# Kernel optimization log

Hardware: AMD Instinct MI355X
Metric: run time of the kernel (lower is better)

Reference implementation:

```python
"""Two-layer hybrid streaming-encoder trunk (chunk-causal), Hymba-style parallel head groups.

Each layer:
  h  = RMSNorm_pre(x)
  z  = h @ w_in                     # one combined projection, columns partitioned:
                                    # [q | k | v] for chunked attention, [u] for multi-scale pooling
  a  = chunked attention with learned clipped relative-position bias (own chunk + 8 previous chunks)
  p  = multi-scale trailing-mean pooling (windows 2/4/8/16 per channel group) minus token,
       per-group linear map, per-channel scale
  x  = x + RMSNorm_post(concat(a, p) @ w_o)
  h  = RMSNorm_pre(x)
  y  = (gelu(dwconv3_causal(h @ w_up)[:F]) * dwconv3_causal(h @ w_up)[F:]) @ w_down
  x  = x + RMSNorm_post(y)

Inputs: x (BATCH, SEQ, D_MODEL) float32 plus per-layer parameters stacked on a leading DEPTH axis.
Output: (BATCH, SEQ, D_MODEL).
"""
import math
import jax, jax.numpy as jnp
from jax import lax
import numpy as np

D_MODEL = 2048
BATCH = 2
SEQ = 16384
DEPTH = 2

CHUNK = 64
LEFT_CHUNKS = 8
BAND = LEFT_CHUNKS + 1

MIX_WIDTH = D_MODEL
ATTN_WIDTH = MIX_WIDTH // 2
POOL_WIDTH = MIX_WIDTH - ATTN_WIDTH
HEAD_DIM = 128
N_HEADS = ATTN_WIDTH // HEAD_DIM
REL_CLIP = 128
POOL_WINDOWS = (2, 4, 8, 16)
N_POOL_GROUPS = len(POOL_WINDOWS)
POOL_GROUP = POOL_WIDTH // N_POOL_GROUPS
IN_WIDTH = 3 * ATTN_WIDTH + POOL_WIDTH

D_FF = 5632
CONV_WIDTH = 3
NORM_EPS = 1e-6


def rms_norm(x, g):
    xf = x.astype(jnp.float32)
    y = xf * lax.rsqrt(jnp.mean(xf * xf, axis=-1, keepdims=True) + NORM_EPS)
    return (y * g.astype(jnp.float32)).astype(x.dtype)


def _band_bias_index():
    q_pos = np.arange(CHUNK) + LEFT_CHUNKS * CHUNK
    k_pos = np.arange(BAND * CHUNK)
    rel = np.clip(q_pos[:, None] - k_pos[None, :], -REL_CLIP, REL_CLIP)
    return (rel + REL_CLIP).astype(np.int32)


def chunked_attention(q, k, v, rel_bias):
    """q, k, v: (B, S, H, Dh); rel_bias: (H, 2*REL_CLIP+1). Returns (B, S, H, Dh)."""
    B, S, H, Dh = q.shape
    N = S // CHUNK
    qc = q.reshape(B, N, CHUNK, H, Dh)
    pad = ((0, 0), (LEFT_CHUNKS * CHUNK, 0), (0, 0), (0, 0))
    kc = jnp.pad(k, pad).reshape(B, N + LEFT_CHUNKS, CHUNK, H, Dh)
    vc = jnp.pad(v, pad).reshape(B, N + LEFT_CHUNKS, CHUNK, H, Dh)
    scale = 1.0 / math.sqrt(Dh)
    scores = jnp.concatenate(
        [jnp.einsum('bnqhd,bnkhd->bnhqk', qc, kc[:, j:j + N],
                    preferred_element_type=jnp.float32) for j in range(BAND)],
        axis=-1) * scale
    bias = rel_bias.astype(jnp.float32)[:, _band_bias_index()]
    scores = scores + bias[None, None]
    key_chunk = np.repeat(np.arange(BAND), CHUNK)
    valid = (jnp.arange(N)[:, None] + key_chunk[None, :]) >= LEFT_CHUNKS
    scores = jnp.where(valid[None, :, None, None, :], scores, jnp.float32(-1e30))
    probs = jax.nn.softmax(scores, axis=-1).astype(v.dtype)
    out = 0.0
    for j in range(BAND):
        out = out + jnp.einsum('bnhqk,bnkhd->bnqhd',
                               probs[..., j * CHUNK:(j + 1) * CHUNK], vc[:, j:j + N])
    return out.reshape(B, S, H, Dh)


def multiscale_pool(u, pool_w, pool_scale):
    """u: (B, S, POOL_WIDTH). Trailing-window means (cumulative-sum form) minus token,
    per-group linear map, per-channel scale. Returns (B, S, POOL_WIDTH)."""
    B, S, _ = u.shape
    uf = u.astype(jnp.float32)
    cs = jnp.cumsum(uf, axis=1)
    pos_count = jnp.arange(1, S + 1, dtype=jnp.float32)
    groups = []
    for g, w in enumerate(POOL_WINDOWS):
        sl = slice(g * POOL_GROUP, (g + 1) * POOL_GROUP)
        csg = cs[..., sl]
        shifted = jnp.pad(csg, ((0, 0), (w, 0), (0, 0)))[:, :S]
        count = jnp.minimum(pos_count, jnp.float32(w))[None, :, None]
        groups.append((csg - shifted) / count - uf[..., sl])
    pooled = jnp.stack(groups, axis=2).astype(u.dtype)
    mixed = jnp.einsum('bsgc,gcd->bsgd', pooled, pool_w).reshape(B, S, POOL_WIDTH)
    return mixed * pool_scale


def causal_dwconv(u, conv_w, conv_b):
    """u: (B, S, C); conv_w: (CONV_WIDTH, C); left-padded depthwise convolution."""
    S = u.shape[1]
    up = jnp.pad(u, ((0, 0), (CONV_WIDTH - 1, 0), (0, 0)))
    out = conv_b
    for t in range(CONV_WIDTH):
        out = out + up[:, t:t + S] * conv_w[t]
    return out


def setup_inputs(seed: int = 0) -> dict:
    key = jax.random.key(seed)
    ks = jax.random.split(key, 16)
    f32 = jnp.float32
    nrm = lambda k, shape, s: jax.random.normal(k, shape, f32) * s
    gain = lambda k, n: 1.0 + 0.02 * jax.random.normal(k, (DEPTH, n), f32)
    return {
        "x": nrm(ks[0], (BATCH, SEQ, D_MODEL), 1.0),
        "pre_mix_g": gain(ks[1], D_MODEL),
        "w_in": nrm(ks[2], (DEPTH, D_MODEL, IN_WIDTH), D_MODEL ** -0.5),
        "rel_bias": nrm(ks[3], (DEPTH, N_HEADS, 2 * REL_CLIP + 1), 0.1),
        "pool_w": nrm(ks[4], (DEPTH, N_POOL_GROUPS, POOL_GROUP, POOL_GROUP), POOL_GROUP ** -0.5),
        "pool_scale": gain(ks[5], POOL_WIDTH),
        "w_o": nrm(ks[6], (DEPTH, MIX_WIDTH, D_MODEL), MIX_WIDTH ** -0.5),
        "post_mix_g": gain(ks[7], D_MODEL),
        "pre_ffn_g": gain(ks[8], D_MODEL),
        "w_up": nrm(ks[9], (DEPTH, D_MODEL, 2 * D_FF), D_MODEL ** -0.5),
        "conv_w": nrm(ks[10], (DEPTH, CONV_WIDTH, 2 * D_FF), CONV_WIDTH ** -0.5),
        "conv_b": nrm(ks[11], (DEPTH, 2 * D_FF), 0.01),
        "w_down": nrm(ks[12], (DEPTH, D_FF, D_MODEL), D_FF ** -0.5),
        "post_ffn_g": gain(ks[13], D_MODEL),
    }


def reference(x, pre_mix_g, w_in, rel_bias, pool_w, pool_scale, w_o, post_mix_g,
              pre_ffn_g, w_up, conv_w, conv_b, w_down, post_ffn_g):
    B, S, _ = x.shape
    for l in range(DEPTH):
        h = rms_norm(x, pre_mix_g[l])
        z = h @ w_in[l]
        q = z[..., :ATTN_WIDTH].reshape(B, S, N_HEADS, HEAD_DIM)
        k = z[..., ATTN_WIDTH:2 * ATTN_WIDTH].reshape(B, S, N_HEADS, HEAD_DIM)
        v = z[..., 2 * ATTN_WIDTH:3 * ATTN_WIDTH].reshape(B, S, N_HEADS, HEAD_DIM)
        u = z[..., 3 * ATTN_WIDTH:]
        a = chunked_attention(q, k, v, rel_bias[l]).reshape(B, S, ATTN_WIDTH)
        p = multiscale_pool(u, pool_w[l], pool_scale[l])
        m = jnp.concatenate([a, p], axis=-1) @ w_o[l]
        x = x + rms_norm(m, post_mix_g[l])
        h = rms_norm(x, pre_ffn_g[l])
        up = causal_dwconv(h @ w_up[l], conv_w[l], conv_b[l])
        y = (jax.nn.gelu(up[..., :D_FF], approximate=True) * up[..., D_FF:]) @ w_down[l]
        x = x + rms_norm(y, post_ffn_g[l])
    return x
```

## Files before the change

### kernel.hip

```cpp
#include <hip/hip_runtime.h>
#include <hip/hip_cooperative_groups.h>
#include <cstdio>
#include <cstdint>
namespace cg = cooperative_groups;

#ifndef MK_COOP
#define MK_COOP 1
#endif

#define LAS __attribute__((address_space(3)))
typedef unsigned short bf16_t;
typedef short bf16x8 __attribute__((ext_vector_type(8)));
typedef float f32x4 __attribute__((ext_vector_type(4)));
typedef float f32x2 __attribute__((ext_vector_type(2)));
typedef unsigned u32x4 __attribute__((ext_vector_type(4)));
typedef unsigned u32x2 __attribute__((ext_vector_type(2)));

constexpr int BATCH = 2, SEQ = 16384, T = BATCH * SEQ, DM = 2048, DEPTH = 2;
constexpr int NH = 8, HD = 128, AW = 1024, PWD = 1024, FF = 5632, FF2 = 11264, INW = 4096, NQKU = 3072;
constexpr int NREL = 257;
constexpr float NORM_EPS = 1e-6f;
constexpr float LOG2E = 1.4426950408889634f;

__device__ __forceinline__ unsigned cvt_pk_bf16(float lo, float hi) { unsigned r; asm volatile("v_cvt_pk_bf16_f32 %0, %1, %2" : "=v"(r) : "v"(lo), "v"(hi)); return r; }
__device__ __forceinline__ float bf_lo(unsigned w) { return __uint_as_float(w << 16); }
__device__ __forceinline__ float bf_hi(unsigned w) { return __uint_as_float(w & 0xffff0000u); }

namespace pg8 {
constexpr int BM = 256, BK = 64, HALF = 128, HTB = HALF * BK * 2, STAGE_BYTES = 8 * HTB, NXCD = 8, WGM = 8;

__host__ __device__ __forceinline__ int lds_byte(int r, int c) { const int st = (r >> 4) * 2 + (c >> 5), rr = r & 15, cc = c & 31, ob = rr * 64 + cc * 2; return st * 1024 + (ob ^ (((ob >> 9) & 1) << 5)); }
__host__ __device__ __forceinline__ void stage_rc(int b, int& R, int& C) { const int st = b / 1024, sb = b % 1024, swz = sb ^ (((sb >> 9) & 1) << 5); R = (st >> 1) * 16 + swz / 64; C = (st & 1) * 32 + (swz % 64) / 2; }
__host__ __device__ __forceinline__ int perm32(int rho) { const int n = rho >> 4, i = rho & 15; return 8 * (i >> 2) + 4 * n + (i & 3); }

struct Unit { int pm, pn; };
struct Gemm { const bf16_t* A; const bf16_t* Bt; int K, lda, ldb, a_col_per_pn; };

struct StaticOrder {
    int nM, nN, nwg, G, c;
    __host__ __device__ void init(int M, int N, int G_, int c_) { nM = M / BM; nN = N / BM; nwg = nM * nN; G = G_; c = c_; }
    __host__ __device__ bool next(int i, Unit& u) const {
        const long L = (long)i * G + c; if (L >= nwg) return false;
        int wgid = (int)L; { const int q = nwg / NXCD, r = nwg % NXCD, xcd = wgid % NXCD, off = wgid / NXCD; wgid = (xcd < r ? xcd * (q + 1) : r * (q + 1) + (xcd - r) * q) + off; }
        const int nig = WGM * nN, gid = wgid / nig, fm = gid * WGM, gsz = (nM - fm) < WGM ? (nM - fm) : WGM;
        u.pm = fm + ((wgid % nig) % gsz); u.pn = (wgid % nig) / gsz; return true;
    }
};

struct EpiStore {
    static constexpr bool PERM = true;
    bf16_t* O; int ldc; int col_off; const float* colscale;
    __device__ __forceinline__ void operator()(const f32x4 (&acc)[2][2][4][2], const Unit& u, int wr, int wc, int fr, int fq) const {
        const int row0 = u.pm * BM + wr * 64 + fr; const int col0 = u.pn * BM + wc * 32 + 8 * fq;
        f32x4 sv[2][2];
#pragma unroll
        for (int bj = 0; bj < 2; ++bj)
#pragma unroll
            for (int n = 0; n < 2; ++n) sv[bj][n] = colscale ? *(const f32x4*)(colscale + col0 + bj * HALF + 4 * n) : (f32x4){1.f, 1.f, 1.f, 1.f};
#pragma unroll
        for (int ai = 0; ai < 2; ++ai)
#pragma unroll
            for (int m = 0; m < 4; ++m) { bf16_t* rowp = O + (size_t)(row0 + ai * HALF + m * 16) * ldc + col_off + col0;
#pragma unroll
                for (int bj = 0; bj < 2; ++bj) { f32x4 v0 = acc[ai][bj][m][0] * sv[bj][0], v1 = acc[ai][bj][m][1] * sv[bj][1];
                    u32x4 w; w.x = cvt_pk_bf16(v0[0], v0[1]); w.y = cvt_pk_bf16(v0[2], v0[3]); w.z = cvt_pk_bf16(v1[0], v1[1]); w.w = cvt_pk_bf16(v1[2], v1[3]);
                    *(u32x4*)(rowp + bj * HALF) = w; } }
    }
};

#define DPPF(old, src, ctrl) __builtin_bit_cast(float, __builtin_amdgcn_update_dpp(__builtin_bit_cast(int, (float)(old)), __builtin_bit_cast(int, (float)(src)), (ctrl), 0xf, 0xf, false))
__device__ __forceinline__ float gelu_tanh(float x) {
    const float u = x * (1.0f + 0.044715f * x * x);
    const float e = __builtin_amdgcn_exp2f(-2.3022081985f * u);
    return x * __builtin_amdgcn_rcpf(1.0f + e);
}
struct EpiUpConv {
    static constexpr bool PERM = true;
    bf16_t* G; const float* cw; const float* cb; float* halo; LAS unsigned char* xl;
    __device__ __forceinline__ void operator()(const f32x4 (&acc)[2][2][4][2], const Unit& u, int wr, int wc, int fr, int fq) const {
        LAS f32x4* X = (LAS f32x4*)xl;
        const int colg = u.pn * 128 + wc * 32 + 8 * fq;
        if (fr >= 14) {
#pragma unroll
            for (int ai = 0; ai < 2; ++ai)
#pragma unroll
                for (int bj = 0; bj < 2; ++bj)
#pragma unroll
                    for (int n = 0; n < 2; ++n) X[(((((ai * 2 + wr) * 4 + wc) * 2 + bj) * 2 + n) * 2 + (fr - 14)) * 4 + fq] = acc[ai][bj][3][n];
            if (wr == 1) {
#pragma unroll
                for (int bj = 0; bj < 2; ++bj)
#pragma unroll
                    for (int n = 0; n < 2; ++n) *(f32x4*)(halo + ((size_t)u.pm * 4 + 2 + (fr - 14)) * FF2 + bj * FF + colg + 4 * n) = acc[1][bj][3][n];
            }
        }
        if (wr == 0 && fr < 2) {
#pragma unroll
            for (int bj = 0; bj < 2; ++bj)
#pragma unroll
                for (int n = 0; n < 2; ++n) *(f32x4*)(halo + ((size_t)u.pm * 4 + fr) * FF2 + bj * FF + colg + 4 * n) = acc[0][bj][0][n];
        }
        asm volatile("s_waitcnt lgkmcnt(0)" ::: "memory"); __builtin_amdgcn_s_barrier(); asm volatile("" ::: "memory");
#pragma unroll
        for (int n = 0; n < 2; ++n) {
            f32x4 w0[2], w1[2], w2[2], bb[2];
#pragma unroll
            for (int bj = 0; bj < 2; ++bj) { const int oc = bj * FF + colg + 4 * n;
                w0[bj] = *(const f32x4*)(cw + oc); w1[bj] = *(const f32x4*)(cw + FF2 + oc); w2[bj] = *(const f32x4*)(cw + 2 * FF2 + oc); bb[bj] = *(const f32x4*)(cb + oc); }
#pragma unroll
            for (int ai = 0; ai < 2; ++ai) {
                const int seg = ai * 2 + wr;
                f32x4 vp[2];
#pragma unroll
                for (int bj = 0; bj < 2; ++bj) { vp[bj] = (f32x4){0.f, 0.f, 0.f, 0.f};
                    if (seg > 0 && fr >= 14) vp[bj] = X[((((((seg - 1) * 4 + wc) * 2 + bj) * 2 + n) * 2 + (fr - 14)) * 4) + fq]; }
#pragma unroll
                for (int m = 0; m < 4; ++m) {
                    f32x4 cv[2];
#pragma unroll
                    for (int bj = 0; bj < 2; ++bj) { const f32x4 cur = acc[ai][bj][m][n]; const f32x4 prv = (m == 0) ? vp[bj] : acc[ai][bj][m == 0 ? 0 : m - 1][n];
#pragma unroll
                        for (int j = 0; j < 4; ++j) { const float t1 = DPPF(0.f, prv[j], 0x121), p1 = DPPF(t1, cur[j], 0x111); const float t2 = DPPF(0.f, prv[j], 0x122), p2 = DPPF(t2, cur[j], 0x112);
                            cv[bj][j] = bb[bj][j] + w0[bj][j] * p2 + w1[bj][j] * p1 + w2[bj][j] * cur[j]; } }
                    f32x4 o;
#pragma unroll
                    for (int j = 0; j < 4; ++j) o[j] = gelu_tanh(cv[0][j]) * cv[1][j];
                    u32x2 w; w.x = cvt_pk_bf16(o[0], o[1]); w.y = cvt_pk_bf16(o[2], o[3]);
                    *(u32x2*)(G + (size_t)(u.pm * BM + ai * HALF + wr * 64 + m * 16 + fr) * FF + colg + 4 * n) = w;
                }
            }
        }
    }
};

template <class Epi, class Sched, bool ALIGN_EPI = false>
__device__ __forceinline__ void gemm_phase(LAS unsigned char* lds, const Gemm g, const Sched& S, const Epi& E) {
    int tid_ = threadIdx.x; asm volatile("" : "+v"(tid_));
    const int tid = tid_, wid = __builtin_amdgcn_readfirstlane(tid >> 6), lane = tid & 63, wr = wid >> 2, wc = wid & 3, fr = lane & 15, fq = lane >> 4;
    const int K = g.K, nt = K / BK;
    unsigned voffA[2], voffB[2];
#pragma unroll
    for (int i = 0; i < 2; ++i) { int R, C; stage_rc(tid * 16 + i * 8192, R, C); const int Rb = Epi::PERM ? ((R & ~31) + perm32(R & 31)) : R;
        voffA[i] = (unsigned)(R * g.lda + C) * 2u; voffB[i] = (unsigned)(Rb * g.ldb + C) * 2u; }
    const size_t kstep = (size_t)(BK * 2);
    const size_t hstepA = (size_t)HALF * g.lda * 2, hstepB = (size_t)HALF * g.ldb * 2;
    const unsigned ldsw = (unsigned)wid * 1024u;
    const int aoff = lds_byte(wr * 64 + fr, fq * 8), boff = lds_byte(wc * 32 + fr, fq * 8);
#define PG8_SA(b, h) (((b) * 2 + (h)) * HTB)
#define PG8_SB(b, h) ((4 + (b) * 2 + (h)) * HTB)
#define PG8_STAGE(bufoff, gbase, voff) do { _Pragma("unroll") for (int _i = 0; _i < 2; ++_i) \
        __builtin_amdgcn_global_load_lds((const unsigned*)((const char*)(gbase) + (voff)[_i]), (LAS unsigned*)(lds + (bufoff) + ldsw + _i * 8192), 16, 0, 0); } while (0)
#define PG8_LDA(dst, b, h) do { _Pragma("unroll") for (int m = 0; m < 4; ++m) _Pragma("unroll") for (int k = 0; k < 2; ++k) dst[m][k] = *(const LAS bf16x8*)(lds + PG8_SA(b, h) + aoff + m * 2048 + k * 1024); } while (0)
#define PG8_LDB(dst, b, h) do { _Pragma("unroll") for (int n = 0; n < 2; ++n) _Pragma("unroll") for (int k = 0; k < 2; ++k) dst[n][k] = *(const LAS bf16x8*)(lds + PG8_SB(b, h) + boff + n * 2048 + k * 1024); } while (0)
#define PG8_MMA(ai, bj, At, Bt) do { __builtin_amdgcn_s_setprio(1); _Pragma("unroll") for (int m = 0; m < 4; ++m) _Pragma("unroll") for (int n = 0; n < 2; ++n) _Pragma("unroll") for (int k = 0; k < 2; ++k) \
        acc[ai][bj][m][n] = __builtin_amdgcn_mfma_f32_16x16x32_bf16(Bt[n][k], At[m][k], acc[ai][bj][m][n], 0, 0, 0); __builtin_amdgcn_s_setprio(0); } while (0)
#define PG8_WAIT_V(n) asm volatile("s_waitcnt vmcnt(" #n ")" ::: "memory")
#define PG8_WAIT_L(n) asm volatile("s_waitcnt lgkmcnt(" #n ")" ::: "memory")
#define PG8_BAR __builtin_amdgcn_s_barrier()
#define PG8_SCHED __builtin_amdgcn_sched_barrier(0)
#define PG8_UA(u) ((const char*)g.A + (size_t)(u).pm * 2 * hstepA + (size_t)(u).pn * (size_t)g.a_col_per_pn * 2)
#define PG8_UB(u) ((const char*)g.Bt + (size_t)(u).pn * 2 * hstepB)
    Unit cur, nxt; int ui = 0;
    if (!S.next(0, cur)) return;
    f32x4 acc[2][2][4][2];
#pragma unroll
    for (int a = 0; a < 2; ++a)
#pragma unroll
        for (int b = 0; b < 2; ++b)
#pragma unroll
            for (int m = 0; m < 4; ++m)
#pragma unroll
                for (int n = 0; n < 2; ++n) acc[a][b][m][n] = (f32x4){0.f, 0.f, 0.f, 0.f};
    bf16x8 At[4][2], B0[2][2], B1[2][2];
    const char* cA = PG8_UA(cur); const char* cB = PG8_UB(cur);
    PG8_STAGE(PG8_SB(0, 0), cB, voffB); PG8_STAGE(PG8_SB(0, 1), cB + hstepB, voffB); PG8_STAGE(PG8_SA(0, 0), cA, voffA); PG8_STAGE(PG8_SA(0, 1), cA + hstepA, voffA);
    if (wr == 1) PG8_BAR;
    PG8_WAIT_V(2); PG8_BAR;
    PG8_STAGE(PG8_SB(1, 0), cB + kstep, voffB); PG8_STAGE(PG8_SA(1, 0), cA + kstep, voffA); PG8_STAGE(PG8_SB(1, 1), cB + hstepB + kstep, voffB);
    PG8_WAIT_V(6); PG8_BAR;
    for (;;) {
        const bool has_next = S.next(ui + 1, nxt);
        const char* nA = has_next ? PG8_UA(nxt) : cA; const char* nB = has_next ? PG8_UB(nxt) : cB;
        for (int t = 0; t < nt; t += 2) {
            const bool last = (t == nt - 2);
            const char* a1 = cA + (size_t)(t + 1) * kstep;
            const char* a2 = last ? nA : cA + (size_t)(t + 2) * kstep; const char* b2 = last ? nB : cB + (size_t)(t + 2) * kstep;
            const char* a3 = a2 + kstep; const char* b3 = b2 + kstep;
            PG8_LDB(B0, 0, 0); PG8_LDB(B1, 0, 1); PG8_SCHED; PG8_LDA(At, 0, 0); PG8_STAGE(PG8_SA(1, 1), a1 + hstepA, voffA);
            PG8_WAIT_V(8); PG8_WAIT_L(0); PG8_BAR; PG8_MMA(0, 0, At, B0); PG8_MMA(0, 1, At, B1); PG8_BAR; PG8_SCHED;
            PG8_LDA(At, 0, 1); PG8_STAGE(PG8_SB(0, 0), b2, voffB); PG8_STAGE(PG8_SB(0, 1), b2 + hstepB, voffB); PG8_STAGE(PG8_SA(0, 0), a2, voffA);
            PG8_WAIT_V(8); PG8_WAIT_L(0); PG8_BAR; PG8_MMA(1, 0, At, B0); PG8_MMA(1, 1, At, B1); PG8_BAR; PG8_SCHED;
            PG8_LDB(B0, 1, 0); PG8_LDB(B1, 1, 1); PG8_SCHED; PG8_LDA(At, 1, 0); PG8_STAGE(PG8_SA(0, 1), a2 + hstepA, voffA);
            PG8_WAIT_V(8); PG8_WAIT_L(0); PG8_BAR; PG8_MMA(0, 0, At, B0); PG8_MMA(0, 1, At, B1); PG8_BAR; PG8_SCHED;
            PG8_LDA(At, 1, 1); PG8_STAGE(PG8_SB(1, 0), b3, voffB); PG8_STAGE(PG8_SB(1, 1), b3 + hstepB, voffB); PG8_STAGE(PG8_SA(1, 0), a3, voffA);
            PG8_WAIT_V(8); PG8_WAIT_L(0); PG8_BAR; PG8_MMA(1, 0, At, B0); PG8_MMA(1, 1, At, B1); PG8_BAR; PG8_SCHED;
        }
        if constexpr (ALIGN_EPI) { if (wr == 0) PG8_BAR; }
        E(acc, cur, wr, wc, fr, fq);
        if (!has_next) break;
#pragma unroll
        for (int a = 0; a < 2; ++a)
#pragma unroll
            for (int b = 0; b < 2; ++b)
#pragma unroll
                for (int m = 0; m < 4; ++m)
#pragma unroll
                    for (int n = 0; n < 2; ++n) acc[a][b][m][n] = (f32x4){0.f, 0.f, 0.f, 0.f};
        cur = nxt; cA = nA; cB = nB; ++ui;
        if constexpr (ALIGN_EPI) { if (wr == 1) PG8_BAR; }
    }
    PG8_WAIT_V(0);
    if constexpr (!ALIGN_EPI) { if (wr == 0) PG8_BAR; }
    PG8_BAR;
#undef PG8_SA
#undef PG8_SB
#undef PG8_STAGE
#undef PG8_LDA
#undef PG8_LDB
#undef PG8_MMA
#undef PG8_WAIT_V
#undef PG8_WAIT_L
#undef PG8_BAR
#undef PG8_SCHED
#undef PG8_UA
#undef PG8_UB
}
}

constexpr size_t MiB = 1u << 20;
constexpr size_t WS_W = 1 * MiB, W_LAYER = 91 * MiB;
constexpr size_t WO_IN = 0, WO_O = 16 * MiB, WO_UP = 24 * MiB, WO_DOWN = 68 * MiB, WO_POOL = 90 * MiB;
constexpr size_t WS_H = 183 * MiB;
constexpr size_t WS_QKU = 311 * MiB, WS_VT = 503 * MiB, WS_CC = 567 * MiB;
constexpr size_t WS_G = 311 * MiB;
constexpr size_t WS_POOLED = 695 * MiB;
constexpr size_t WS_MY = 759 * MiB;
constexpr size_t WS_HALO = 887 * MiB;
constexpr size_t WS_END = 909 * MiB;

constexpr int RING_BYTES = 131072, XCH_OFF = RING_BYTES, LDS_BYTES = 147456;

struct Args {
    const float* x; const float* pre_mix_g; const float* w_in; const float* rel_bias; const float* pool_w; const float* pool_scale; const float* w_o;
    const float* post_mix_g; const float* pre_ffn_g; const float* w_up; const float* conv_w; const float* conv_b; const float* w_down; const float* post_ffn_g;
    float* out; unsigned char* ws; int ph_lo, ph_hi, coop, pad;
};

__device__ __forceinline__ float wave_sum(float v) {
#pragma unroll
    for (int o = 1; o < 64; o <<= 1) v += __shfl_xor(v, o);
    return v;
}
__device__ __forceinline__ unsigned f2bf(float f) { unsigned u = __builtin_bit_cast(unsigned, f); return (u + 0x7fffu + ((u >> 16) & 1u)) >> 16; }
__device__ __forceinline__ unsigned pk2(float lo, float hi) { return f2bf(lo) | (f2bf(hi) << 16); }

__device__ __forceinline__ void transpose_item(const float* W, int N, bf16_t* WT, int ldk, int k0, int n0, int drow0, LAS float* scr, int lane) {
#pragma unroll 8
    for (int i = 0; i < 32; ++i) { const int kk = 2 * i + (lane >> 5); scr[kk * 33 + (lane & 31)] = W[(size_t)(k0 + kk) * N + n0 + (lane & 31)]; }
    asm volatile("s_waitcnt lgkmcnt(0)" ::: "memory");
    const int c = lane & 7;
#pragma unroll
    for (int j = 0; j < 4; ++j) { const int n = (lane >> 3) + 8 * j; const LAS float* s = scr + (8 * c) * 33 + n;
        u32x4 o; o.x = pk2(s[0 * 33], s[1 * 33]); o.y = pk2(s[2 * 33], s[3 * 33]); o.z = pk2(s[4 * 33], s[5 * 33]); o.w = pk2(s[6 * 33], s[7 * 33]);
        *(u32x4*)(WT + (size_t)(drow0 + n) * ldk + k0 + 8 * c) = o; }
    asm volatile("s_waitcnt lgkmcnt(0)" ::: "memory");
}

__device__ __forceinline__ void rms_row_to_bf16(const float* xrow, const float* g, bf16_t* orow, int lane) {
    f32x4 v[8]; float s = 0.f;
#pragma unroll
    for (int j = 0; j < 4; ++j) { v[2 * j] = *(const f32x4*)(xrow + 8 * (lane + 64 * j)); v[2 * j + 1] = *(const f32x4*)(xrow + 8 * (lane + 64 * j) + 4); }
#pragma unroll
    for (int j = 0; j < 8; ++j) s += (v[j].x * v[j].x + v[j].y * v[j].y) + (v[j].z * v[j].z + v[j].w * v[j].w);
    const float rstd = 1.0f / sqrtf(wave_sum(s) * (1.0f / DM) + NORM_EPS);
#pragma unroll
    for (int j = 0; j < 4; ++j) { const int c = 8 * (lane + 64 * j); const f32x4 g0 = *(const f32x4*)(g + c), g1 = *(const f32x4*)(g + c + 4); const f32x4 a = v[2 * j] * rstd * g0, b = v[2 * j + 1] * rstd * g1;
        u32x4 w; w.x = cvt_pk_bf16(a.x, a.y); w.y = cvt_pk_bf16(a.z, a.w); w.z = cvt_pk_bf16(b.x, b.y); w.w = cvt_pk_bf16(b.z, b.w); *(u32x4*)(orow + c) = w; }
}

__device__ __forceinline__ void res_norm_row(const bf16_t* mrow, const float* xin, float* xout, const float* g1, const float* g2, bf16_t* hrow, int lane) {
    f32x4 v[8]; float s = 0.f;
#pragma unroll
    for (int j = 0; j < 4; ++j) { const u32x4 w = *(const u32x4*)(mrow + 8 * (lane + 64 * j));
        v[2 * j] = (f32x4){bf_lo(w.x), bf_hi(w.x), bf_lo(w.y), bf_hi(w.y)}; v[2 * j + 1] = (f32x4){bf_lo(w.z), bf_hi(w.z), bf_lo(w.w), bf_hi(w.w)}; }
#pragma unroll
    for (int j = 0; j < 8; ++j) s += (v[j].x * v[j].x + v[j].y * v[j].y) + (v[j].z * v[j].z + v[j].w * v[j].w);
    const float rstd = 1.0f / sqrtf(wave_sum(s) * (1.0f / DM) + NORM_EPS);
    float s2 = 0.f;
#pragma unroll
    for (int j = 0; j < 8; ++j) { const int c = 8 * (lane + 64 * (j >> 1)) + 4 * (j & 1); const f32x4 gg = *(const f32x4*)(g1 + c); const f32x4 xi = *(const f32x4*)(xin + c);
        v[j] = xi + v[j] * rstd * gg; *(f32x4*)(xout + c) = v[j]; s2 += (v[j].x * v[j].x + v[j].y * v[j].y) + (v[j].z * v[j].z + v[j].w * v[j].w); }
    if (hrow) {
        const float rstd2 = 1.0f / sqrtf(wave_sum(s2) * (1.0f / DM) + NORM_EPS);
#pragma unroll
        for (int j = 0; j < 4; ++j) { const int c = 8 * (lane + 64 * j); const f32x4 g0 = *(const f32x4*)(g2 + c), g1v = *(const f32x4*)(g2 + c + 4); const f32x4 a = v[2 * j] * rstd2 * g0, b = v[2 * j + 1] * rstd2 * g1v;
            u32x4 w; w.x = cvt_pk_bf16(a.x, a.y); w.y = cvt_pk_bf16(a.z, a.w); w.z = cvt_pk_bf16(b.x, b.y); w.w = cvt_pk_bf16(b.z, b.w); *(u32x4*)(hrow + c) = w; }
    }
}

constexpr int AT_BT = 0, AT_BUF = 8448, AT_KSTR = 272, AT_VSTR = 144, AT_VOFF = 64 * AT_KSTR, AT_BUFSZ = AT_VOFF + 128 * AT_VSTR;
static_assert(AT_BUF + 2 * AT_BUFSZ <= RING_BYTES, "attention LDS");
__device__ __forceinline__ void attn_phase(LAS unsigned char* lds, const bf16_t* QKU, const bf16_t* VT, bf16_t* CC, const float* relb, int vcu, int G) {
    int tid_ = threadIdx.x; asm volatile("" : "+v"(tid_));
    const int tid = tid_, wid = __builtin_amdgcn_readfirstlane(tid >> 6), lane = tid & 63, fr = lane & 15, fq = lane >> 4;
    LAS float* bt = (LAS float*)(lds + AT_BT);
    for (int i = tid; i < NH * NREL; i += 512) bt[(i / NREL) * 260 + (i % NREL)] = relb[i] * LOG2E;
    __syncthreads();
    const float SC = 0.08838834764831845f * LOG2E;
    for (int unit = vcu; unit < BATCH * NH * 128; unit += G) {
        const int bh = unit >> 7, np = unit & 127, b = bh >> 3, h = bh & 7;
        const int qc = 2 * np + (wid >> 2), ql = (wid & 3) * 16 + fr;
        const size_t trow = (size_t)b * SEQ + qc * 64 + ql;
        bf16x8 Qf[4];
#pragma unroll
        for (int ds = 0; ds < 4; ++ds) Qf[ds] = *(const bf16x8*)(QKU + trow * NQKU + h * HD + 32 * ds + 8 * fq);
        const int kc_lo = (2 * np - 8) > 0 ? (2 * np - 8) : 0, kc_hi = 2 * np + 1;
        const int my_lo = (qc - 8) > 0 ? (qc - 8) : 0, my_hi = qc;
        f32x4 O[8];
#pragma unroll
        for (int d = 0; d < 8; ++d) O[d] = (f32x4){0.f, 0.f, 0.f, 0.f};
        float mrun = -1e30f, lrun = 0.f;
        const LAS float* bth = bt + h * 260;
        const int kr0 = tid >> 4, kc16 = tid & 15, vr0 = tid >> 3, vc16 = tid & 7;
        const bf16_t* ksrc = QKU + ((size_t)b * SEQ + kr0) * NQKU + AW + h * HD + kc16 * 8;
        const bf16_t* vsrc = VT + (size_t)(h * HD + vr0) * T + (size_t)b * SEQ + vc16 * 8;
        const int kdst = kr0 * AT_KSTR + kc16 * 16, vdst = AT_VOFF + vr0 * AT_VSTR + vc16 * 16;
        u32x4 kreg[2], vreg[2];
#define AT_LOAD(kc) do { kreg[0] = *(const u32x4*)(ksrc + (size_t)(kc) * 64 * NQKU); kreg[1] = *(const u32x4*)(ksrc + ((size_t)(kc) * 64 + 32) * NQKU); \
                         vreg[0] = *(const u32x4*)(vsrc + (size_t)(kc) * 64); vreg[1] = *(const u32x4*)(vsrc + (size_t)64 * T + (size_t)(kc) * 64); } while (0)
#define AT_STORE(buf) do { LAS unsigned char* bb_ = lds + AT_BUF + (buf) * AT_BUFSZ; *(LAS u32x4*)(bb_ + kdst) = kreg[0]; *(LAS u32x4*)(bb_ + kdst + 32 * AT_KSTR) = kreg[1]; \
                           *(LAS u32x4*)(bb_ + vdst) = vreg[0]; *(LAS u32x4*)(bb_ + vdst + 64 * AT_VSTR) = vreg[1]; } while (0)
        AT_LOAD(kc_lo); AT_STORE(0);
        __syncthreads();
        for (int kc = kc_lo; kc <= kc_hi; ++kc) {
            const int cur = (kc - kc_lo) & 1;
            if (kc < kc_hi) AT_LOAD(kc + 1);
            if (kc >= my_lo && kc <= my_hi) {
                const LAS unsigned char* Kb = lds + AT_BUF + cur * AT_BUFSZ; const LAS unsigned char* Vb = Kb + AT_VOFF;
                f32x4 s[4];
#pragma unroll
                for (int kb = 0; kb < 4; ++kb) { s[kb] = (f32x4){0.f, 0.f, 0.f, 0.f};
                    const int krow = 32 * (kb >> 1) + 8 * (fr >> 2) + 4 * (kb & 1) + (fr & 3);
#pragma unroll
                    for (int ds = 0; ds < 4; ++ds) { const bf16x8 kf = *(const LAS bf16x8*)(Kb + krow * AT_KSTR + (32 * ds + 8 * fq) * 2);
                        s[kb] = __builtin_amdgcn_mfma_f32_16x16x32_bf16(kf, Qf[ds], s[kb], 0, 0, 0); } }
                const int dch = qc - kc;
                if (dch >= 3) { const float cbias = bth[256];
#pragma unroll
                    for (int kb = 0; kb < 4; ++kb) s[kb] = s[kb] * SC + cbias;
                } else {
                    const int rb = 64 * dch + ql - 8 * fq + 128;
#pragma unroll
                    for (int kb = 0; kb < 4; ++kb)
#pragma unroll
                        for (int j = 0; j < 4; ++j) { int idx = rb - (32 * (kb >> 1) + 4 * (kb & 1) + j); idx = idx > 256 ? 256 : idx; s[kb][j] = s[kb][j] * SC + bth[idx]; }
                }
                float mx = s[0][0];
#pragma unroll
                for (int kb = 0; kb < 4; ++kb)
#pragma unroll
                    for (int j = 0; j < 4; ++j) mx = fmaxf(mx, s[kb][j]);
                mx = fmaxf(mx, __shfl_xor(mx, 16)); mx = fmaxf(mx, __shfl_xor(mx, 32));
                const float mnew = fmaxf(mrun, mx), alpha = __builtin_amdgcn_exp2f(mrun - mnew); mrun = mnew;
                float ps = 0.f;
#pragma unroll
                for (int kb = 0; kb < 4; ++kb)
#pragma unroll
                    for (int j = 0; j < 4; ++j) { s[kb][j] = __builtin_amdgcn_exp2f(s[kb][j] - mnew); ps += s[kb][j]; }
                lrun = lrun * alpha + ps;
#pragma unroll
                for (int d = 0; d < 8; ++d) O[d] = O[d] * alpha;
                bf16x8 Pf[2];
#pragma unroll
                for (int ks = 0; ks < 2; ++ks) { u32x4 w; w.x = cvt_pk_bf16(s[2 * ks][0], s[2 * ks][1]); w.y = cvt_pk_bf16(s[2 * ks][2], s[2 * ks][3]);
                    w.z = cvt_pk_bf16(s[2 * ks + 1][0], s[2 * ks + 1][1]); w.w = cvt_pk_bf16(s[2 * ks + 1][2], s[2 * ks + 1][3]); Pf[ks] = __builtin_bit_cast(bf16x8, w); }
#pragma unroll
                for (int d = 0; d < 8; ++d)
#pragma unroll
                    for (int ks = 0; ks < 2; ++ks) { const bf16x8 vf = *(const LAS bf16x8*)(Vb + (16 * d + fr) * AT_VSTR + (32 * ks + 8 * fq) * 2);
                        O[d] = __builtin_amdgcn_mfma_f32_16x16x32_bf16(vf, Pf[ks], O[d], 0, 0, 0); }
            }
            if (kc < kc_hi) AT_STORE(cur ^ 1);
            __syncthreads();
        }
#undef AT_LOAD
#undef AT_STORE
        float lt = lrun; lt += __shfl_xor(lt, 16); lt += __shfl_xor(lt, 32);
        const float inv = 1.0f / lt;
        bf16_t* op = CC + trow * DM + h * HD + 4 * fq;
#pragma unroll
        for (int d = 0; d < 8; ++d) { const f32x4 o = O[d] * inv; u32x2 w; w.x = cvt_pk_bf16(o[0], o[1]); w.y = cvt_pk_bf16(o[2], o[3]); *(u32x2*)(op + 16 * d) = w; }
    }
}

constexpr int N_PHASES = 1 + 9 * DEPTH;
__global__ void __launch_bounds__(512, 2) fwd_megakernel(Args a) {
    extern __shared__ __attribute__((aligned(16))) unsigned char lds_raw[];
    LAS unsigned char* lds = (LAS unsigned char*)lds_raw;
    const int wave = __builtin_amdgcn_readfirstlane((int)threadIdx.x >> 6);
    const int G = gridDim.x, bx = blockIdx.x;
#define OPAQUE_TID() int tid = threadIdx.x; asm volatile("" : "+v"(tid)); const int lane = tid & 63; (void)lane
    const int vcu = (G % 8 == 0) ? (bx % 8) * (G / 8) + bx / 8 : bx;
    const int gw = vcu * 8 + wave, NGW = G * 8;
    unsigned char* ws = a.ws;
    bf16_t* Hb = (bf16_t*)(ws + WS_H); bf16_t* QKU = (bf16_t*)(ws + WS_QKU); bf16_t* VT = (bf16_t*)(ws + WS_VT); bf16_t* CC = (bf16_t*)(ws + WS_CC);
    bf16_t* Gb = (bf16_t*)(ws + WS_G); bf16_t* PL = (bf16_t*)(ws + WS_POOLED); bf16_t* MY = (bf16_t*)(ws + WS_MY); float* HALO = (float*)(ws + WS_HALO);
    const int lo = a.ph_lo, hi = a.ph_hi;
    int ph = 0;
#define IN_PH() (lo <= ph && ph < hi)
#define END_PH() do { ++ph; if (a.coop && lo < ph && ph < hi) cg::this_grid().sync(); } while (0)

    if (IN_PH()) {
        OPAQUE_TID();
        LAS float* scr = (LAS float*)(lds + wave * 16384);
        constexpr int I_IN = (DM / 64) * (INW / 32), I_O = (DM / 64) * (DM / 32), I_UP = (DM / 64) * (FF2 / 32), I_DN = (FF / 64) * (DM / 32), I_PL = 4 * (256 / 64) * (256 / 32);
        constexpr int I_LAYER = I_IN + I_O + I_UP + I_DN + I_PL;
        for (int it = gw; it < DEPTH * I_LAYER; it += NGW) {
            const int l = it / I_LAYER; int r = it % I_LAYER;
            unsigned char* wl = ws + WS_W + (size_t)l * W_LAYER;
            if (r < I_IN) { const int nblk = INW / 32, kb = r / nblk, nb = r % nblk, n0 = 32 * nb;
                const int drow = n0 < 2048 ? n0 : (n0 < 3072 ? n0 + 1024 : n0 - 1024);
                transpose_item(a.w_in + (size_t)l * DM * INW, INW, (bf16_t*)(wl + WO_IN), DM, 64 * kb, n0, drow, scr, lane); continue; } r -= I_IN;
            if (r < I_O) { const int nblk = DM / 32, kb = r / nblk, nb = r % nblk;
                transpose_item(a.w_o + (size_t)l * DM * DM, DM, (bf16_t*)(wl + WO_O), DM, 64 * kb, 32 * nb, 32 * nb, scr, lane); continue; } r -= I_O;
            if (r < I_UP) { const int nblk = FF2 / 32, kb = r / nblk, nb = r % nblk, n0 = 32 * nb;
                const int half = n0 >= FF ? 1 : 0, cc = n0 - half * FF; const int drow = 256 * (cc >> 7) + 128 * half + (cc & 127);
                transpose_item(a.w_up + (size_t)l * DM * FF2, FF2, (bf16_t*)(wl + WO_UP), DM, 64 * kb, n0, drow, scr, lane); continue; } r -= I_UP;
            if (r < I_DN) { const int nblk = DM / 32, kb = r / nblk, nb = r % nblk;
                transpose_item(a.w_down + (size_t)l * FF * DM, DM, (bf16_t*)(wl + WO_DOWN), FF, 64 * kb, 32 * nb, 32 * nb, scr, lane); continue; } r -= I_DN;
            { const int gidx = r / 32, rr = r % 32, kb = rr / 8, nb = rr % 8;
                transpose_item(a.pool_w + ((size_t)l * 4 + gidx) * 65536, 256, (bf16_t*)(wl + WO_POOL) + (size_t)gidx * 65536, 256, 64 * kb, 32 * nb, 32 * nb, scr, lane); }
        }
        for (int m = gw; m < T; m += NGW) rms_row_to_bf16(a.x + (size_t)m * DM, a.pre_mix_g, Hb + (size_t)m * DM, lane);
    }
    END_PH();

    for (int l = 0; l < DEPTH; ++l) {
        unsigned char* wl = ws + WS_W + (size_t)l * W_LAYER;
        const bf16_t* Win = (const bf16_t*)(wl + WO_IN); const bf16_t* Wo = (const bf16_t*)(wl + WO_O); const bf16_t* Wup = (const bf16_t*)(wl + WO_UP);
        const bf16_t* Wdn = (const bf16_t*)(wl + WO_DOWN); const bf16_t* Wpl = (const bf16_t*)(wl + WO_POOL);
        if (IN_PH()) {
            { pg8::Gemm g{Hb, Win, DM, DM, DM, 0}; pg8::StaticOrder S; S.init(T, NQKU, G, bx); pg8::EpiStore E{QKU, NQKU, 0, nullptr};
              pg8::gemm_phase<pg8::EpiStore, pg8::StaticOrder, true>(lds, g, S, E); }
            { pg8::Gemm g{Win + (size_t)NQKU * DM, Hb, DM, DM, DM, 0}; pg8::StaticOrder S; S.init(AW, T, G, bx); pg8::EpiStore E{VT, T, 0, nullptr};
              pg8::gemm_phase<pg8::EpiStore, pg8::StaticOrder, true>(lds, g, S, E); }
        }
        END_PH();
        if (IN_PH()) {
            attn_phase(lds, QKU, VT, CC, a.rel_bias + (size_t)l * NH * NREL, vcu, G);
            OPAQUE_TID();
            for (int item = bx * 512 + tid; item < (T / 32) * 128; item += G * 512) {
                const int cv = item & 127, tb = item >> 7; const int c0 = cv * 8, grp = cv >> 5, w = 2 << grp;
                const int r0 = tb * 32, s0 = r0 % SEQ;
                const bf16_t* up = QKU + 2048 + c0;
                float sum[8];
#pragma unroll
                for (int e = 0; e < 8; ++e) sum[e] = 0.f;
                for (int i = 1; i < w; ++i) if (s0 - i >= 0) { const u32x4 q = *(const u32x4*)(up + (size_t)(r0 - i) * NQKU);
                    sum[0] += bf_lo(q.x); sum[1] += bf_hi(q.x); sum[2] += bf_lo(q.y); sum[3] += bf_hi(q.y); sum[4] += bf_lo(q.z); sum[5] += bf_hi(q.z); sum[6] += bf_lo(q.w); sum[7] += bf_hi(q.w); }
                for (int i = 0; i < 32; ++i) {
                    const int s = s0 + i; const u32x4 q = *(const u32x4*)(up + (size_t)(r0 + i) * NQKU);
                    const float cu[8] = {bf_lo(q.x), bf_hi(q.x), bf_lo(q.y), bf_hi(q.y), bf_lo(q.z), bf_hi(q.z), bf_lo(q.w), bf_hi(q.w)};
                    const float ic = 1.0f / (float)((s + 1) < w ? (s + 1) : w);
                    float o[8];
#pragma unroll
                    for (int e = 0; e < 8; ++e) { sum[e] += cu[e]; o[e] = sum[e] * ic - cu[e]; }
                    u32x4 ow; ow.x = cvt_pk_bf16(o[0], o[1]); ow.y = cvt_pk_bf16(o[2], o[3]); ow.z = cvt_pk_bf16(o[4], o[5]); ow.w = cvt_pk_bf16(o[6], o[7]);
                    *(u32x4*)(PL + (size_t)(r0 + i) * PWD + c0) = ow;
                    if (s - w + 1 >= 0) { const u32x4 p = *(const u32x4*)(up + (size_t)(r0 + i - w + 1) * NQKU);
                        sum[0] -= bf_lo(p.x); sum[1] -= bf_hi(p.x); sum[2] -= bf_lo(p.y); sum[3] -= bf_hi(p.y); sum[4] -= bf_lo(p.z); sum[5] -= bf_hi(p.z); sum[6] -= bf_lo(p.w); sum[7] -= bf_hi(p.w); }
                }
            }
        }
        END_PH();
        if (IN_PH()) {
            pg8::Gemm g{PL, Wpl, 256, PWD, 256, 256}; pg8::StaticOrder S; S.init(T, PWD, G, bx); pg8::EpiStore E{CC, DM, AW, a.pool_scale + (size_t)l * PWD};
            pg8::gemm_phase<pg8::EpiStore, pg8::StaticOrder, true>(lds, g, S, E);
        }
        END_PH();
        if (IN_PH()) {
            pg8::Gemm g{CC, Wo, DM, DM, DM, 0}; pg8::StaticOrder S; S.init(T, DM, G, bx); pg8::EpiStore E{MY, DM, 0, nullptr};
            pg8::gemm_phase<pg8::EpiStore, pg8::StaticOrder, true>(lds, g, S, E);
        }
        END_PH();
        if (IN_PH()) {
            OPAQUE_TID();
            const float* xin = (l == 0) ? a.x : a.out;
            for (int m = gw; m < T; m += NGW) res_norm_row(MY + (size_t)m * DM, xin + (size_t)m * DM, a.out + (size_t)m * DM, a.post_mix_g + (size_t)l * DM, a.pre_ffn_g + (size_t)l * DM, Hb + (size_t)m * DM, lane);
        }
        END_PH();
        if (IN_PH()) {
            pg8::Gemm g{Hb, Wup, DM, DM, DM, 0}; pg8::StaticOrder S; S.init(T, FF2, G, bx);
            pg8::EpiUpConv E{Gb, a.conv_w + (size_t)l * 3 * FF2, a.conv_b + (size_t)l * FF2, HALO, lds + XCH_OFF};
            pg8::gemm_phase<pg8::EpiUpConv, pg8::StaticOrder, true>(lds, g, S, E);
        }
        END_PH();
        if (IN_PH()) {
            OPAQUE_TID();
            const float* cw = a.conv_w + (size_t)l * 3 * FF2; const float* cb = a.conv_b + (size_t)l * FF2;
            for (int item = bx * 512 + tid; item < 128 * 2 * FF; item += G * 512) {
                const int c = item % FF, rr = (item / FF) & 1, pm = item / (2 * FF);
                float o2[2];
#pragma unroll
                for (int hf = 0; hf < 2; ++hf) { const int oc = hf * FF + c;
                    const float* hc = HALO + (size_t)pm * 4 * FF2 + oc; const float* hp = HALO + (size_t)(pm - 1) * 4 * FF2 + oc;
                    const bool first = (pm % 64) == 0;
                    const float r254 = first ? 0.f : hp[2 * FF2], r255 = first ? 0.f : hp[3 * FF2], r0v = hc[0], r1v = hc[FF2];
                    const float p2 = rr == 0 ? r254 : r255, p1 = rr == 0 ? r255 : r0v, cu = rr == 0 ? r0v : r1v;
                    o2[hf] = cb[oc] + cw[oc] * p2 + cw[FF2 + oc] * p1 + cw[2 * FF2 + oc] * cu; }
                const float o = pg8::gelu_tanh(o2[0]) * o2[1];
                Gb[(size_t)(pm * 256 + rr) * FF + c] = (bf16_t)f2bf(o);
            }
        }
        END_PH();
        if (IN_PH()) {
            pg8::Gemm g{Gb, Wdn, FF, FF, FF, 0}; pg8::StaticOrder S; S.init(T, DM, G, bx); pg8::EpiStore E{MY, DM, 0, nullptr};
            pg8::gemm_phase<pg8::EpiStore, pg8::StaticOrder, true>(lds, g, S, E);
        }
        END_PH();
        if (IN_PH()) {
            OPAQUE_TID();
            const bool lastl = (l == DEPTH - 1);
            for (int m = gw; m < T; m += NGW) res_norm_row(MY + (size_t)m * DM, a.out + (size_t)m * DM, a.out + (size_t)m * DM, a.post_ffn_g + (size_t)l * DM,
                                                            lastl ? nullptr : a.pre_mix_g + (size_t)(l + 1) * DM, lastl ? nullptr : Hb + (size_t)m * DM, lane);
        }
        END_PH();
    }
#undef IN_PH
#undef END_PH
}

extern "C" void kernel_launch(void* const* d_in, const int* in_sizes, int n_in, void* d_out, int out_size, void* d_ws, size_t ws_size, hipStream_t stream) {
    static int grid = 0;
    if (grid == 0) {
        if (n_in != 14 || out_size != T * DM || ws_size < WS_END) { fprintf(stderr, "kernel_launch: unexpected problem (n_in %d out %d ws %zu)\n", n_in, out_size, ws_size); grid = -1; return; }
        int dev = 0, cus = 0, per_cu = 0;
        hipGetDevice(&dev); hipDeviceGetAttribute(&cus, hipDeviceAttributeMultiprocessorCount, dev);
        hipFuncSetAttribute((const void*)fwd_megakernel, hipFuncAttributeMaxDynamicSharedMemorySize, LDS_BYTES);
        hipOccupancyMaxActiveBlocksPerMultiprocessor(&per_cu, (const void*)fwd_megakernel, 512, LDS_BYTES);
        (void)hipGetLastError();
        if (per_cu < 1) { fprintf(stderr, "kernel_launch: occupancy query says %d blocks per CU\n", per_cu); per_cu = 1; }
        grid = cus;
    }
    if (grid < 0) return;
    Args a{};
    a.x = (const float*)d_in[0]; a.pre_mix_g = (const float*)d_in[1]; a.w_in = (const float*)d_in[2]; a.rel_bias = (const float*)d_in[3]; a.pool_w = (const float*)d_in[4];
    a.pool_scale = (const float*)d_in[5]; a.w_o = (const float*)d_in[6]; a.post_mix_g = (const float*)d_in[7]; a.pre_ffn_g = (const float*)d_in[8]; a.w_up = (const float*)d_in[9];
    a.conv_w = (const float*)d_in[10]; a.conv_b = (const float*)d_in[11]; a.w_down = (const float*)d_in[12]; a.post_ffn_g = (const float*)d_in[13];
    a.out = (float*)d_out; a.ws = (unsigned char*)d_ws; a.pad = 0;
#if MK_COOP
    a.ph_lo = 0; a.ph_hi = N_PHASES; a.coop = 1;
    void* args[] = {&a};
    hipError_t e = hipLaunchCooperativeKernel((const void*)fwd_megakernel, dim3(grid), dim3(512), args, LDS_BYTES, stream);
    if (e != hipSuccess) fprintf(stderr, "cooperative launch failed: %s (grid %d)\n", hipGetErrorString(e), grid);
#else
    for (int p = 0; p < N_PHASES; ++p) { a.ph_lo = p; a.ph_hi = p + 1; a.coop = 0; hipLaunchKernelGGL(fwd_megakernel, dim3(grid), dim3(512), LDS_BYTES, stream, a); }
#endif
}
```

Baseline: 6.897 ms.

## Replace cooperative grid sync with hierarchical per-XCD atomic barrier

Swaps cg::this_grid().sync() between megakernel phases for a custom two-level barrier. Blocks first synchronise on a per-XCD counter, then one representative per XCD joins a top-level counter, with generation words and spin-with-sleep waits. The goal is cheaper phase barriers by keeping most atomic traffic inside each XCD. In exchange it adds timeout and escape logic, and correctness now depends on the XCC id register read and on barrier words in the start of the workspace, which is reset by block 0.

Measured after the change: 6.665 ms. -3.4%, faster.

```diff
diff --git a/kernel.hip b/kernel.hip
--- a/kernel.hip
+++ b/kernel.hip
@@ -238,7 +238,7 @@
 constexpr size_t WS_HALO = 887 * MiB;
 constexpr size_t WS_END = 909 * MiB;
 
-constexpr int RING_BYTES = 131072, XCH_OFF = RING_BYTES, LDS_BYTES = 147456;
+constexpr int RING_BYTES = 131072, XCH_OFF = RING_BYTES, XB_ST_OFF = XCH_OFF + 12288, LDS_BYTES = 147456;
 
 struct Args {
     const float* x; const float* pre_mix_g; const float* w_in; const float* rel_bias; const float* pool_w; const float* pool_scale; const float* w_o;
@@ -393,6 +393,67 @@
     }
 }
 
+#define XB_TMO      128
+#define XB_XCNT(j)  (256  + 64 * (j))
+#define XB_XSUB(j)  (1280 + 64 * (j))
+#define XB_XGEN(j)  (2304 + 64 * (j))
+#define XB_TOP      3328
+#define XB_TOPGEN   3392
+#define XCD_BAR_WORDS 3456
+#define XB_SPIN_CAP (1u << 18)
+__device__ __forceinline__ unsigned xb_ld(unsigned* p)              { return __hip_atomic_load(p, __ATOMIC_RELAXED, __HIP_MEMORY_SCOPE_AGENT); }
+__device__ __forceinline__ unsigned xb_add(unsigned* p, unsigned v) { return __hip_atomic_fetch_add(p, v, __ATOMIC_RELAXED, __HIP_MEMORY_SCOPE_AGENT); }
+__device__ __forceinline__ unsigned xb_xcc_id() { return (unsigned)__builtin_amdgcn_s_getreg((3 << 11) | 20) & 0xFu; }
+#define XB_SPIN(cond, bar) do { unsigned _sp = 0; while (cond) { __builtin_amdgcn_s_sleep(1); \
+    if ((++_sp & 255u) == 0u) { if (xb_ld(&(bar)[XB_TMO])) break; if (_sp > XB_SPIN_CAP) { atomicAdd(&(bar)[XB_TMO], 1u); break; } } } } while (0)
+struct XcdBarrier { unsigned* bar; unsigned x; volatile LAS unsigned* st; };
+__device__ __forceinline__ XcdBarrier xcd_barrier_post(unsigned* bar, volatile LAS unsigned* st) {
+    XcdBarrier b; b.bar = bar; b.x = xb_xcc_id(); b.st = st;
+    if (threadIdx.x == 0) (void)xb_add(&bar[XB_XCNT(b.x)], 1u);
+    return b;
+}
+__device__ __forceinline__ void xcd_barrier_complete(unsigned* bar, unsigned x, unsigned& nloc, unsigned& nx) {
+    const unsigned G = gridDim.x * gridDim.y * gridDim.z;
+    unsigned sum, cnt, mine, sp = 0u;
+    for (;;) {
+        sum = 0u; cnt = 0u; mine = 0u;
+#pragma unroll
+        for (unsigned j = 0; j < 16; ++j) { const unsigned c = xb_ld(&bar[XB_XCNT(j)]); sum += c; cnt += (c > 0u) ? 1u : 0u; mine = (j == x) ? c : mine; }
+        if (sum == G) break;
+        __builtin_amdgcn_s_sleep(1);
+        if ((++sp & 255u) == 0u) { if (xb_ld(&bar[XB_TMO])) break; if (sp > XB_SPIN_CAP) { atomicAdd(&bar[XB_TMO], 1u); break; } }
+    }
+    nloc = mine > 0u ? mine : 1u; nx = cnt > 0u ? cnt : 1u;
+}
+__device__ __forceinline__ void xcd_barrier(const XcdBarrier& b) {
+    asm volatile("s_waitcnt vmcnt(0)" ::: "memory");
+    __syncthreads();
+    if (threadIdx.x == 0) {
+        unsigned* bar = b.bar;
+        __builtin_amdgcn_s_waitcnt(0);
+        unsigned nloc = b.st[0], nx = b.st[1];
+        if (nloc == 0u) { xcd_barrier_complete(bar, b.x, nloc, nx); b.st[0] = nloc; b.st[1] = nx; }
+        const unsigned old = xb_add(&bar[XB_XSUB(b.x)], 1u);
+        const unsigned gen = old / nloc;
+        if (old + 1u == (gen + 1u) * nloc) {
+            __builtin_amdgcn_fence(__ATOMIC_RELEASE, "agent");
+            asm volatile("s_waitcnt vmcnt(0)" ::: "memory");
+            const unsigned og = xb_add(&bar[XB_TOP], 1u);
+            const unsigned tg = og / nx;
+            if (og + 1u == (tg + 1u) * nx) xb_add(&bar[XB_TOPGEN], 1u);
+            else XB_SPIN(xb_ld(&bar[XB_TOPGEN]) == tg, bar);
+            __builtin_amdgcn_fence(__ATOMIC_ACQUIRE, "agent");
+            xb_add(&bar[XB_XGEN(b.x)], 1u);
+            asm volatile("s_waitcnt vmcnt(0)" ::: "memory");
+        } else {
+            XB_SPIN(xb_ld(&bar[XB_XGEN(b.x)]) == gen, bar);
+            __builtin_amdgcn_fence(__ATOMIC_ACQUIRE, "agent");
+            asm volatile("s_waitcnt vmcnt(0)" ::: "memory");
+        }
+    }
+    __syncthreads();
+}
+
 constexpr int N_PHASES = 1 + 9 * DEPTH;
 __global__ void __launch_bounds__(512, 2) fwd_megakernel(Args a) {
     extern __shared__ __attribute__((aligned(16))) unsigned char lds_raw[];
@@ -408,7 +469,11 @@
     const int lo = a.ph_lo, hi = a.ph_hi;
     int ph = 0;
 #define IN_PH() (lo <= ph && ph < hi)
-#define END_PH() do { ++ph; if (a.coop && lo < ph && ph < hi) cg::this_grid().sync(); } while (0)
+#define END_PH() do { ++ph; if (a.coop && lo < ph && ph < hi) { if (ph == 1) { cg::this_grid().sync(); xbar = xcd_barrier_post(barw, (volatile LAS unsigned*)(lds + XB_ST_OFF)); } else xcd_barrier(xbar); } } while (0)
+    unsigned* barw = (unsigned*)ws;
+    XcdBarrier xbar; xbar.bar = barw; xbar.x = 0; xbar.st = (volatile LAS unsigned*)(lds + XB_ST_OFF);
+    if (a.coop) { if (bx == 0) for (int i = threadIdx.x; i < XCD_BAR_WORDS; i += 512) __hip_atomic_store(barw + i, 0u, __ATOMIC_RELAXED, __HIP_MEMORY_SCOPE_AGENT);
+        if (threadIdx.x < 2) ((volatile LAS unsigned*)(lds + XB_ST_OFF))[threadIdx.x] = 0u; __syncthreads(); }
 
     if (IN_PH()) {
         OPAQUE_TID();
```
